# Kernel optimization log

Hardware: AMD Instinct MI355X
Metric: run time of the kernel (lower is better)

Reference implementation:

```python
"""Hybrid bidirectional encoder layer (parallel head groups, Hymba-style), applied to two request groups with the same weights.

Inputs:
  x_prompt (BATCH, SEQ, D_MODEL), x_sample (DEC_BATCH, DEC_SEQ, D_MODEL)
  c_prompt (BATCH, D_MODEL), c_sample (DEC_BATCH, D_MODEL)  per-sequence conditioning vectors
  per-layer weights stacked on a leading DEPTH axis.
Outputs: (y_prompt (BATCH, SEQ, D_MODEL), y_sample (DEC_BATCH, DEC_SEQ, D_MODEL)).

Per layer:
  adaLN: silu(c) @ w_ada + b_ada -> shift/scale/gate for the mixer and FFN sub-layers.
  mixer sub-layer: sandwich RMSNorm; one combined input projection whose columns are split into
    [pool channels | q low-rank latent | kv low-rank latent | shared rotary key];
    head group A: centred multi-scale mean pooling (windows 2,4,8,16) minus token, per-group linear, per-channel scale;
    head group B: bidirectional multi-head latent attention with decoupled rotary key;
    per-group output RMSNorm, concat, one output projection, post RMSNorm, gated residual add.
  FFN sub-layer: sandwich RMSNorm, adaLN modulation, SwiGLU, post RMSNorm, gated residual add.
"""
import jax, jax.numpy as jnp
from jax import lax

D_MODEL = 1024
BATCH = 8
SEQ = 8192
DEPTH = 1
DEC_BATCH = 1
DEC_SEQ = 16384

POOL_WIDTH = 256
POOL_WINDOWS = (2, 4, 8, 16)
N_POOL_GROUPS = 4
POOL_GROUP_DIM = POOL_WIDTH // N_POOL_GROUPS
N_HEADS = 6
QK_NOPE_DIM = 128
QK_ROPE_DIM = 64
QK_HEAD_DIM = QK_NOPE_DIM + QK_ROPE_DIM
V_HEAD_DIM = 128
ATTN_WIDTH = N_HEADS * V_HEAD_DIM
MIX_WIDTH = POOL_WIDTH + ATTN_WIDTH
Q_LORA_RANK = 384
KV_LORA_RANK = 256
IN_WIDTH = POOL_WIDTH + Q_LORA_RANK + KV_LORA_RANK + QK_ROPE_DIM
D_FF = -(-8 * D_MODEL // (3 * 256)) * 256
Q_BLOCK = 128
ROPE_THETA = 10000.0
EPS = 1e-6
N_MOD = 6


def rms_norm(x, g):
    xf = x.astype(jnp.float32)
    y = xf * lax.rsqrt(jnp.mean(xf * xf, axis=-1, keepdims=True) + EPS)
    return (y * g.astype(jnp.float32)).astype(x.dtype)


def rope_tables(S):
    inv_freq = ROPE_THETA ** (-jnp.arange(0, QK_ROPE_DIM, 2, dtype=jnp.float32) / QK_ROPE_DIM)
    ang = jnp.arange(S, dtype=jnp.float32)[:, None] * inv_freq[None, :]
    return jnp.cos(ang), jnp.sin(ang)


def apply_rope(x, cos, sin):
    half = QK_ROPE_DIM // 2
    x1, x2 = x[..., :half], x[..., half:]
    cos = cos.astype(x.dtype)
    sin = sin.astype(x.dtype)
    return jnp.concatenate([x1 * cos - x2 * sin, x2 * cos + x1 * sin], axis=-1)


def multiscale_pool(u, pool_w, pool_scale):
    B, S, _ = u.shape
    ug = u.astype(jnp.float32).reshape(B, S, N_POOL_GROUPS, POOL_GROUP_DIM)
    cs = jnp.concatenate([jnp.zeros((B, 1, N_POOL_GROUPS, POOL_GROUP_DIM), jnp.float32),
                          jnp.cumsum(ug, axis=1)], axis=1)
    t = jnp.arange(S)[:, None]
    w = jnp.array(POOL_WINDOWS, dtype=jnp.int32)[None, :]
    lo = jnp.clip(t - w // 2, 0, S)
    hi = jnp.clip(t + w - w // 2, 0, S)
    gidx = jnp.arange(N_POOL_GROUPS)[None, :]
    win_sum = cs[:, hi, gidx] - cs[:, lo, gidx]
    count = (hi - lo).astype(jnp.float32)[None, :, :, None]
    pooled = win_sum / count - ug
    mixed = jnp.einsum('bsgc,gcd->bsgd', pooled.astype(u.dtype), pool_w)
    return mixed.reshape(B, S, POOL_WIDTH) * pool_scale


def mla_attention(cq, ckv, k_pe, g_q_a, w_uq, g_kv_a, w_ukv):
    B, S, _ = cq.shape
    cos, sin = rope_tables(S)
    q = (rms_norm(cq, g_q_a) @ w_uq).reshape(B, S, N_HEADS, QK_HEAD_DIM)
    kv = (rms_norm(ckv, g_kv_a) @ w_ukv).reshape(B, S, N_HEADS, QK_NOPE_DIM + V_HEAD_DIM)
    scale = QK_HEAD_DIM ** -0.5
    q_nope = q[..., :QK_NOPE_DIM] * scale
    q_pe = apply_rope(q[..., QK_NOPE_DIM:], cos[:, None, :], sin[:, None, :]) * scale
    k_nope = kv[..., :QK_NOPE_DIM]
    v = kv[..., QK_NOPE_DIM:]
    k_rot = apply_rope(k_pe, cos, sin)
    nb = S // Q_BLOCK
    qn_b = q_nope.reshape(B, nb, Q_BLOCK, N_HEADS, QK_NOPE_DIM).transpose(1, 0, 2, 3, 4)
    qr_b = q_pe.reshape(B, nb, Q_BLOCK, N_HEADS, QK_ROPE_DIM).transpose(1, 0, 2, 3, 4)

    def block(args):
        qn, qr = args
        s = (jnp.einsum('bqhd,bkhd->bhqk', qn, k_nope)
             + jnp.einsum('bqhr,bkr->bhqk', qr, k_rot)).astype(jnp.float32)
        p = jax.nn.softmax(s, axis=-1).astype(v.dtype)
        return jnp.einsum('bhqk,bkhd->bqhd', p, v)

    o = lax.map(block, (qn_b, qr_b))
    return o.transpose(1, 0, 2, 3, 4).reshape(B, S, ATTN_WIDTH)


def encoder_layer(x, c, w_ada, b_ada, g_mix_pre, g_mix_post, w_in, pool_w, pool_scale,
                  g_q_a, w_uq, g_kv_a, w_ukv, g_pool_out, g_attn_out, w_out,
                  g_ffn_pre, g_ffn_post, w_gate, w_up, w_down):
    B, S, D = x.shape
    mod = (jax.nn.silu(c) @ w_ada + b_ada).reshape(B, N_MOD, 1, D)
    shift1, scale1, gate1 = mod[:, 0], mod[:, 1], mod[:, 2]
    shift2, scale2, gate2 = mod[:, 3], mod[:, 4], mod[:, 5]

    h = rms_norm(x, g_mix_pre) * (1 + scale1) + shift1
    z = h @ w_in
    u, cq, ckv, k_pe = jnp.split(
        z, [POOL_WIDTH, POOL_WIDTH + Q_LORA_RANK, POOL_WIDTH + Q_LORA_RANK + KV_LORA_RANK], axis=-1)
    pool_out = multiscale_pool(u, pool_w, pool_scale)
    attn_out = mla_attention(cq, ckv, k_pe, g_q_a, w_uq, g_kv_a, w_ukv)
    merged = jnp.concatenate([rms_norm(pool_out, g_pool_out),
                              rms_norm(attn_out, g_attn_out)], axis=-1) @ w_out
    x = x + gate1 * rms_norm(merged, g_mix_post)

    h = rms_norm(x, g_ffn_pre) * (1 + scale2) + shift2
    f = (jax.nn.silu(h @ w_gate) * (h @ w_up)) @ w_down
    return x + gate2 * rms_norm(f, g_ffn_post)


def setup_inputs(seed: int = 0) -> dict:
    key = jax.random.key(seed)
    ks = jax.random.split(key, 32)
    f32 = jnp.float32
    L = DEPTH

    def nrm(k, shape, scale):
        return jax.random.normal(k, shape, f32) * scale

    def gain(k, n):
        return 1.0 + 0.05 * jax.random.normal(k, (L, n), f32)

    return {
        'x_prompt': nrm(ks[0], (BATCH, SEQ, D_MODEL), 1.0),
        'x_sample': nrm(ks[1], (DEC_BATCH, DEC_SEQ, D_MODEL), 1.0),
        'c_prompt': nrm(ks[2], (BATCH, D_MODEL), 1.0),
        'c_sample': nrm(ks[3], (DEC_BATCH, D_MODEL), 1.0),
        'w_ada': nrm(ks[4], (L, D_MODEL, N_MOD * D_MODEL), D_MODEL ** -0.5),
        'b_ada': nrm(ks[5], (L, N_MOD * D_MODEL), 0.1),
        'g_mix_pre': gain(ks[6], D_MODEL),
        'g_mix_post': gain(ks[7], D_MODEL),
        'w_in': nrm(ks[8], (L, D_MODEL, IN_WIDTH), D_MODEL ** -0.5),
        'pool_w': nrm(ks[9], (L, N_POOL_GROUPS, POOL_GROUP_DIM, POOL_GROUP_DIM), POOL_GROUP_DIM ** -0.5),
        'pool_scale': gain(ks[10], POOL_WIDTH),
        'g_q_a': gain(ks[11], Q_LORA_RANK),
        'w_uq': nrm(ks[12], (L, Q_LORA_RANK, N_HEADS * QK_HEAD_DIM), Q_LORA_RANK ** -0.5),
        'g_kv_a': gain(ks[13], KV_LORA_RANK),
        'w_ukv': nrm(ks[14], (L, KV_LORA_RANK, N_HEADS * (QK_NOPE_DIM + V_HEAD_DIM)), KV_LORA_RANK ** -0.5),
        'g_pool_out': gain(ks[15], POOL_WIDTH),
        'g_attn_out': gain(ks[16], ATTN_WIDTH),
        'w_out': nrm(ks[17], (L, MIX_WIDTH, D_MODEL), MIX_WIDTH ** -0.5),
        'g_ffn_pre': gain(ks[18], D_MODEL),
        'g_ffn_post': gain(ks[19], D_MODEL),
        'w_gate': nrm(ks[20], (L, D_MODEL, D_FF), D_MODEL ** -0.5),
        'w_up': nrm(ks[21], (L, D_MODEL, D_FF), D_MODEL ** -0.5),
        'w_down': nrm(ks[22], (L, D_FF, D_MODEL), D_FF ** -0.5),
    }


def reference(x_prompt, x_sample, c_prompt, c_sample, w_ada, b_ada, g_mix_pre, g_mix_post,
              w_in, pool_w, pool_scale, g_q_a, w_uq, g_kv_a, w_ukv, g_pool_out, g_attn_out,
              w_out, g_ffn_pre, g_ffn_post, w_gate, w_up, w_down):
    def run(x, c):
        for l in range(DEPTH):
            x = encoder_layer(x, c, w_ada[l], b_ada[l], g_mix_pre[l], g_mix_post[l], w_in[l],
                              pool_w[l], pool_scale[l], g_q_a[l], w_uq[l], g_kv_a[l], w_ukv[l],
                              g_pool_out[l], g_attn_out[l], w_out[l], g_ffn_pre[l], g_ffn_post[l],
                              w_gate[l], w_up[l], w_down[l])
        return x

    y_prompt = run(x_prompt, c_prompt)
    y_sample = run(x_sample, c_sample)
    return (y_prompt, y_sample)
```

## Files before the change

### kernel.hip

```cpp
#include <hip/hip_runtime.h>
#include <hip/hip_cooperative_groups.h>
#include <cstdio>
#include <cstdint>
namespace cg = cooperative_groups;

#ifndef MK_PER_PHASE
#define MK_PER_PHASE 0
#endif

constexpr int DM = 1024, T_P = 65536, T_S = 16384, TT = T_P + T_S, SEQ_P = 8192, SEQ_S = 16384, NBATCH = 9;
constexpr int NH = 6, DQK = 192, DNOPE = 128, DROPE = 64, DV = 128, QLR = 384, KVLR = 256, DFF = 2816, POOLW = 256;
constexpr int LDQ_ = NH * DQK  , LDKV_ = NH * DNOPE  ;
constexpr float EPS = 1e-6f;
constexpr float QSCALE = 0.07216878364870322f * 1.4426950408889634f;

namespace pg8 {
#define PG8_LAS __attribute__((address_space(3)))
typedef unsigned short bf16_t;
typedef short bf16x8 __attribute__((ext_vector_type(8)));
typedef float f32x4 __attribute__((ext_vector_type(4)));
typedef unsigned u32x4 __attribute__((ext_vector_type(4)));
constexpr int BM = 256, BK = 64, HALF = 128, HTB = HALF * BK * 2  , STAGE_BYTES = 8 * HTB, NXCD = 8, WGM = 8;

__host__ __device__ __forceinline__ int lds_byte(int r, int c) { const int st = (r >> 4) * 2 + (c >> 5), rr = r & 15, cc = c & 31, ob = rr * 64 + cc * 2; return st * 1024 + (ob ^ (((ob >> 9) & 1) << 5)); }
// ... 472 lines not shown
#undef DMA_K
#undef DMA_KN
#undef DMA_KR
#undef DMA_V
#undef RESC
}
#undef KSWZ
#undef KRSWZ
#undef SBAR
}

constexpr int NWAVES = 8, NTHREADS = 512;
constexpr size_t MiB = 1u << 20;
constexpr size_t WS_SS = 0;
constexpr size_t WS_MOD = 2 * MiB;
constexpr size_t WS_ROPE = 3 * MiB;
constexpr size_t WS_WIN = 7 * MiB, WS_WUQ = 9 * MiB, WS_WUKV = 10 * MiB, WS_WOUT = 11 * MiB, WS_WGU = 13 * MiB, WS_WD = 24 * MiB;
constexpr size_t WS_HB = 32 * MiB;
constexpr size_t WS_U = 192 * MiB, WS_CQ = 232 * MiB, WS_CKV = 292 * MiB, WS_KR = 332 * MiB;
constexpr size_t WS_Q = 342 * MiB, WS_KN = 522 * MiB, WS_V = 642 * MiB, WS_MX = 762 * MiB, WS_END = 922 * MiB;
constexpr size_t WS_MG = WS_Q;
constexpr size_t WS_ACT = WS_U;
constexpr size_t WS_F = WS_V;
static_assert(WS_ACT + (size_t)TT * DFF * 2 <= WS_F && WS_F + (size_t)TT * DM * 2 <= WS_END && WS_WD + (size_t)DM * DFF * 2 <= WS_HB, "d_ws map");
constexpr int LDS_BYTES = 147456;
constexpr int MISC_OFF = 131072 + 320;
constexpr size_t WS_BAR = 1835008;

#define LAS __attribute__((address_space(3)))
typedef unsigned short bf16;
typedef float f32x4 __attribute__((ext_vector_type(4)));
typedef unsigned v4u __attribute__((ext_vector_type(4)));
typedef unsigned v2u __attribute__((ext_vector_type(2)));
__device__ __forceinline__ unsigned pkbf(float lo, float hi) { unsigned r; asm volatile("v_cvt_pk_bf16_f32 %0, %1, %2" : "=v"(r) : "v"(lo), "v"(hi)); return r; }
__device__ __forceinline__ float bf2f(unsigned short b) { return __uint_as_float((unsigned)b << 16); }
__device__ __forceinline__ float wave_sum(float v) {
#pragma unroll
    for (int o = 1; o < 64; o <<= 1) v += __shfl_xor(v, o);
    return v;
}

struct Params { const float* in[23]; float* out; unsigned char* ws; int ph_lo, ph_hi; };
enum { I_XP = 0, I_XS, I_CP, I_CS, I_WADA, I_BADA, I_GMIXPRE, I_GMIXPOST, I_WIN, I_POOLW, I_POOLSCALE, I_GQA, I_WUQ, I_GKVA, I_WUKV, I_GPOOLOUT, I_GATTNOUT, I_WOUT, I_GFFNPRE, I_GFFNPOST, I_WGATE, I_WUP, I_WDOWN };

struct WSrc { const float* p; int col; };
__device__ __forceinline__ WSrc wmap(const Params& a, int mat, int n) {
    if (mat == 0) {
        if (n >= 960) return {nullptr, 0};
        if (n < 896) return {a.in[I_WIN], n};
        const int pp = n - 896, ch = pp >> 5, w = pp & 31, nn = (w >> 2) & 1, i = 16 * ch + 4 * (w >> 3) + (w & 3); return {a.in[I_WIN], 896 + i + 32 * nn};
    } else if (mat == 1) {
        const int cc = n >> 5, w = n & 31; if (cc >= 36) return {nullptr, 0};
        const int h = cc / 6, j6 = cc - 6 * h;
        if (j6 < 4) return {a.in[I_WUQ], h * DQK + 32 * j6 + w};
        const int nn = (w >> 2) & 1, i = 16 * (j6 - 4) + 4 * (w >> 3) + (w & 3); return {a.in[I_WUQ], h * DQK + DNOPE + i + 32 * nn};
    } else if (mat == 2) return {a.in[I_WUKV], n};
    else if (mat == 3) return {a.in[I_WOUT], n};
    else if (mat == 4) { const int cc = n >> 5, w = n & 31, nn = w >> 4; return {nn ? a.in[I_WUP] : a.in[I_WGATE], 16 * cc + (w & 15)}; }
    return {a.in[I_WDOWN], n};
}
__device__ __forceinline__ float wgain(const Params& a, int mat, int k) {
    if (mat == 1) return a.in[I_GQA][k];
    if (mat == 2) return a.in[I_GKVA][k];
    if (mat == 3) return k < POOLW ? a.in[I_GPOOLOUT][k] : a.in[I_GATTNOUT][k - POOLW];
    return 1.0f;
}
__device__ __forceinline__ void p0_transpose_item(const Params& a, int mat, int K, int Nsrc, int Ndst, bf16* WT, LAS float* scr, int item, int lane) {
    const int nblk = Ndst / 32, kb = item / nblk, nb = item % nblk, k0 = 64 * kb, n0 = 32 * nb;
    const WSrc s = wmap(a, mat, n0 + (lane & 31));
#pragma unroll 8
    for (int i = 0; i < 32; ++i) { const int kk = 2 * i + (lane >> 5); scr[kk * 33 + (lane & 31)] = s.p ? s.p[(size_t)(k0 + kk) * Nsrc + s.col] * wgain(a, mat, k0 + kk) : 0.f; }
    asm volatile("s_waitcnt lgkmcnt(0)" ::: "memory");
    const int c = lane & 7;
#pragma unroll
    for (int j = 0; j < 4; ++j) { const int n = (lane >> 3) + 8 * j; const LAS float* sp = scr + (8 * c) * 33 + n;
        v4u o; o.x = pkbf(sp[0 * 33], sp[1 * 33]); o.y = pkbf(sp[2 * 33], sp[3 * 33]); o.z = pkbf(sp[4 * 33], sp[5 * 33]); o.w = pkbf(sp[6 * 33], sp[7 * 33]);
        *(v4u*)(WT + (size_t)(n0 + n) * K + k0 + 8 * c) = o; }
    asm volatile("s_waitcnt lgkmcnt(0)" ::: "memory");
}
__constant__ double INV_FREQ[32] = {1.0, 0.7498942093324559, 0.5623413251903491, 0.4216965034285822, 0.31622776601683794, 0.23713737056616552, 0.1778279410038923, 0.1333521432163324,
    0.1, 0.07498942093324558, 0.05623413251903491, 0.042169650342858224, 0.03162277660168379, 0.023713737056616554, 0.01778279410038923, 0.01333521432163324,
    0.01, 0.007498942093324558, 0.005623413251903491, 0.004216965034285823, 0.0031622776601683794, 0.0023713737056616554, 0.0017782794100389228, 0.001333521432163324,
    0.001, 0.0007498942093324559, 0.0005623413251903491, 0.00042169650342858224, 0.00031622776601683794, 0.00023713737056616554, 0.00017782794100389227, 0.0001333521432163324};
__device__ __forceinline__ void rope_entry(float* dst, int s, int i) {
    const double ang = (double)s * INV_FREQ[i];
    const double q = __builtin_rint(ang * 0.6366197723675814);
    double r = __builtin_fma(-q, 1.5707963267948966, ang); r = __builtin_fma(-q, 6.123233995736766e-17, r);
    const double r2 = r * r;
    const double sn = r * (1.0 + r2 * (-1.0 / 6 + r2 * (1.0 / 120 + r2 * (-1.0 / 5040 + r2 * (1.0 / 362880 + r2 * (-1.0 / 39916800 + r2 * (1.0 / 6227020800.0)))))));
    const double cn = 1.0 + r2 * (-0.5 + r2 * (1.0 / 24 + r2 * (-1.0 / 720 + r2 * (1.0 / 40320 + r2 * (-1.0 / 3628800 + r2 * (1.0 / 479001600 + r2 * (-1.0 / 87178291200.0)))))));
    const int qi = (int)((long long)q & 3);
    const double c = (qi == 0) ? cn : (qi == 1) ? -sn : (qi == 2) ? -cn : sn;
    const double sv = (qi == 0) ? sn : (qi == 1) ? cn : (qi == 2) ? -sn : -cn;
    dst[0] = (float)c; dst[1] = (float)sv;
}
__device__ __forceinline__ void p0a_prologue(const Params& a, LAS unsigned char* lds) {
    const int tid = threadIdx.x, lane = tid & 63, wave = __builtin_amdgcn_readfirstlane(tid >> 6);
    unsigned char* ws = a.ws;
    const int G = gridDim.x, gw = blockIdx.x * NWAVES + wave, NGW = G * NWAVES, gt = blockIdx.x * NTHREADS + tid, NGT = G * NTHREADS;
    { f32x4* z = (f32x4*)(ws + WS_SS); for (int i = gt; i < 5 * TT / 4; i += NGT) z[i] = (f32x4){0.f, 0.f, 0.f, 0.f}; }
    { float* rt = (float*)(ws + WS_ROPE); for (int i = gt; i < SEQ_S * 32; i += NGT) rope_entry(rt + 2 * (size_t)i, i >> 5, i & 31); }
    {
        LAS float* scr = (LAS float*)(lds + wave * 16384);
        constexpr int I0 = 16 * 32, I1 = 6 * 40, I2 = 4 * 48, I3 = 16 * 32, I4 = 16 * 176, I5 = 44 * 32;
        constexpr int NITEMS = I0 + I1 + I2 + I3 + I4 + I5;
        for (int it = gw; it < NITEMS; it += NGW) {
            int r = it;
            if (r < I0) { p0_transpose_item(a, 0, DM, 960, 1024, (bf16*)(ws + WS_WIN), scr, r, lane); continue; } r -= I0;
            if (r < I1) { p0_transpose_item(a, 1, QLR, LDQ_, 1280, (bf16*)(ws + WS_WUQ), scr, r, lane); continue; } r -= I1;
            if (r < I2) { p0_transpose_item(a, 2, KVLR, 1536, 1536, (bf16*)(ws + WS_WUKV), scr, r, lane); continue; } r -= I2;
            if (r < I3) { p0_transpose_item(a, 3, DM, DM, DM, (bf16*)(ws + WS_WOUT), scr, r, lane); continue; } r -= I3;
            if (r < I4) { p0_transpose_item(a, 4, DM, DFF, 2 * DFF, (bf16*)(ws + WS_WGU), scr, r, lane); continue; } r -= I4;
            p0_transpose_item(a, 5, DFF, DM, DM, (bf16*)(ws + WS_WD), scr, r, lane);
        }
    }
    __syncthreads();
    for (int bb = blockIdx.x; bb < 96; bb += G) {
        float accb[NBATCH];
#pragma unroll
        for (int b = 0; b < NBATCH; ++b) accb[b] = 0.f;
        const float* wa = a.in[I_WADA] + bb * 64 + lane;
        for (int k0 = wave * 128; k0 < wave * 128 + 128; k0 += 16) {
            float w[16];
#pragma unroll
            for (int kk = 0; kk < 16; ++kk) w[kk] = wa[(size_t)(k0 + kk) * 6144];
#pragma unroll
            for (int kk = 0; kk < 16; ++kk) {
#pragma unroll
                for (int b = 0; b < NBATCH; ++b) { const float c = (b < 8) ? a.in[I_CP][b * DM + k0 + kk] : a.in[I_CS][k0 + kk]; accb[b] += (c / (1.0f + __expf(-c))) * w[kk]; } }
        }
        LAS float* red = (LAS float*)lds;
#pragma unroll
        for (int b = 0; b < NBATCH; ++b) red[(wave * NBATCH + b) * 64 + lane] = accb[b];
        __syncthreads();
        for (int idx = tid; idx < NBATCH * 64; idx += NTHREADS) { const int b = idx >> 6, l = idx & 63; float s = a.in[I_BADA][bb * 64 + l];
#pragma unroll
            for (int w = 0; w < 8; ++w) s += red[(w * NBATCH + b) * 64 + l];
            ((float*)(ws + WS_MOD))[b * 6144 + bb * 64 + l] = s; }
        __syncthreads();
    }
}

__device__ __forceinline__ const float* xrow_ptr(const Params& a, int t) { return t < T_P ? a.in[I_XP] + (size_t)t * DM : a.in[I_XS] + (size_t)(t - T_P) * DM; }
__device__ __forceinline__ int batch_of(int t) { return t < T_P ? (t >> 13) : 8; }
__device__ __forceinline__ void st4bf(bf16* p, f32x4 v) { v2u w; w.x = pkbf(v[0], v[1]); w.y = pkbf(v[2], v[3]); *(v2u*)p = w; }
__device__ __forceinline__ f32x4 ld4bf(const bf16* p) { const v2u w = *(const v2u*)p; return (f32x4){__uint_as_float(w.x << 16), __uint_as_float(w.x & 0xffff0000u), __uint_as_float(w.y << 16), __uint_as_float(w.y & 0xffff0000u)}; }

__device__ __forceinline__ void wave_sum2(float& a, float& b) {
#pragma unroll
    for (int o = 1; o < 64; o <<= 1) { const float ta = __shfl_xor(a, o), tb = __shfl_xor(b, o); a += ta; b += tb; }
}
__device__ __forceinline__ float ssq4(f32x4 v) { return (v[0] * v[0] + v[1] * v[1]) + (v[2] * v[2] + v[3] * v[3]); }
#define ROWS_SETUP const int tid = threadIdx.x, lane = tid & 63, wave = __builtin_amdgcn_readfirstlane(tid >> 6); \
    const int NGW = gridDim.x * NWAVES, gw = blockIdx.x * NWAVES + wave, per = (((TT + NGW - 1) / NGW) + 1) & ~1, t_lo = gw * per, t_hi = min(TT, t_lo + per); (void)tid;
__device__ __forceinline__ void p0b_rows(const Params& a) {
    ROWS_SETUP
    const float* mod = (const float*)(a.ws + WS_MOD); bf16* HB = (bf16*)(a.ws + WS_HB);
    int bcur = -1; f32x4 A0[4], S1[4];
    for (int t = t_lo; t < t_hi; t += 2) {
        const int b = batch_of(t);
        if (b != bcur) { bcur = b;
#pragma unroll
            for (int j = 0; j < 4; ++j) { const int c = 4 * lane + 256 * j; const f32x4 g = *(const f32x4*)(a.in[I_GMIXPRE] + c), sc = *(const f32x4*)(mod + b * 6144 + 1024 + c);
                A0[j] = g * (sc + 1.0f); S1[j] = *(const f32x4*)(mod + b * 6144 + c); } }
        const f32x4* xr = (const f32x4*)xrow_ptr(a, t) + lane; f32x4 v[2][4]; float s0 = 0.f, s1 = 0.f;
#pragma unroll
        for (int j = 0; j < 4; ++j) { v[0][j] = xr[64 * j]; v[1][j] = xr[256 + 64 * j]; }
#pragma unroll
        for (int j = 0; j < 4; ++j) { s0 += ssq4(v[0][j]); s1 += ssq4(v[1][j]); }
        wave_sum2(s0, s1);
        const float r0 = 1.0f / sqrtf(s0 * (1.0f / DM) + EPS), r1 = 1.0f / sqrtf(s1 * (1.0f / DM) + EPS);
#pragma unroll
        for (int j = 0; j < 4; ++j) { st4bf(HB + (size_t)t * DM + 4 * lane + 256 * j, v[0][j] * r0 * A0[j] + S1[j]); st4bf(HB + (size_t)(t + 1) * DM + 4 * lane + 256 * j, v[1][j] * r1 * A0[j] + S1[j]); }
    }
}
__device__ __forceinline__ void p6_rows(const Params& a) {
    ROWS_SETUP
    const float* mod = (const float*)(a.ws + WS_MOD); bf16* HB = (bf16*)(a.ws + WS_HB); const bf16* MG = (const bf16*)(a.ws + WS_MG);
    const float* ssm = (const float*)(a.ws + WS_SS) + 3 * (size_t)TT;
    int bcur = -1; f32x4 A1[4], B2[4], S2[4];
    for (int t = t_lo; t < t_hi; t += 2) {
        const int b = batch_of(t);
        if (b != bcur) { bcur = b;
#pragma unroll
            for (int j = 0; j < 4; ++j) { const int c = 4 * lane + 256 * j;
                A1[j] = *(const f32x4*)(mod + b * 6144 + 2048 + c) * *(const f32x4*)(a.in[I_GMIXPOST] + c);
                B2[j] = *(const f32x4*)(a.in[I_GFFNPRE] + c) * (*(const f32x4*)(mod + b * 6144 + 4096 + c) + 1.0f);
                S2[j] = *(const f32x4*)(mod + b * 6144 + 3072 + c); } }
        const float rm0 = 1.0f / sqrtf(ssm[t] * (1.0f / DM) + EPS), rm1 = 1.0f / sqrtf(ssm[t + 1] * (1.0f / DM) + EPS);
        const f32x4* xr = (const f32x4*)xrow_ptr(a, t) + lane; f32x4 v[2][4], mg[2][4]; float s0 = 0.f, s1 = 0.f;
#pragma unroll
        for (int j = 0; j < 4; ++j) { v[0][j] = xr[64 * j]; v[1][j] = xr[256 + 64 * j];
            mg[0][j] = ld4bf(MG + (size_t)t * DM + 4 * lane + 256 * j); mg[1][j] = ld4bf(MG + (size_t)(t + 1) * DM + 4 * lane + 256 * j); }
#pragma unroll
        for (int j = 0; j < 4; ++j) { v[0][j] = v[0][j] + A1[j] * (mg[0][j] * rm0); v[1][j] = v[1][j] + A1[j] * (mg[1][j] * rm1); s0 += ssq4(v[0][j]); s1 += ssq4(v[1][j]); }
        wave_sum2(s0, s1);
        const float r0 = 1.0f / sqrtf(s0 * (1.0f / DM) + EPS), r1 = 1.0f / sqrtf(s1 * (1.0f / DM) + EPS);
        f32x4* orow = (f32x4*)(a.out + (size_t)t * DM) + lane;
#pragma unroll
        for (int j = 0; j < 4; ++j) { orow[64 * j] = v[0][j]; orow[256 + 64 * j] = v[1][j];
            st4bf(HB + (size_t)t * DM + 4 * lane + 256 * j, v[0][j] * r0 * B2[j] + S2[j]); st4bf(HB + (size_t)(t + 1) * DM + 4 * lane + 256 * j, v[1][j] * r1 * B2[j] + S2[j]); }
    }
}
__device__ __forceinline__ void p9_rows(const Params& a) {
    ROWS_SETUP
    const float* mod = (const float*)(a.ws + WS_MOD); const bf16* FB = (const bf16*)(a.ws + WS_F);
    const float* ssf = (const float*)(a.ws + WS_SS) + 4 * (size_t)TT;
    int bcur = -1; f32x4 A2[4];
    for (int t = t_lo; t < t_hi; t += 2) {
        const int b = batch_of(t);
        if (b != bcur) { bcur = b;
#pragma unroll
            for (int j = 0; j < 4; ++j) { const int c = 4 * lane + 256 * j; A2[j] = *(const f32x4*)(mod + b * 6144 + 5120 + c) * *(const f32x4*)(a.in[I_GFFNPOST] + c); } }
        const float rf0 = 1.0f / sqrtf(ssf[t] * (1.0f / DM) + EPS), rf1 = 1.0f / sqrtf(ssf[t + 1] * (1.0f / DM) + EPS);
        f32x4* orow = (f32x4*)(a.out + (size_t)t * DM) + lane; f32x4 x1[2][4], f[2][4];
#pragma unroll
        for (int j = 0; j < 4; ++j) { x1[0][j] = orow[64 * j]; x1[1][j] = orow[256 + 64 * j];
            f[0][j] = ld4bf(FB + (size_t)t * DM + 4 * lane + 256 * j); f[1][j] = ld4bf(FB + (size_t)(t + 1) * DM + 4 * lane + 256 * j); }
#pragma unroll
        for (int j = 0; j < 4; ++j) { orow[64 * j] = x1[0][j] + A2[j] * (f[0][j] * rf0); orow[256 + 64 * j] = x1[1][j] + A2[j] * (f[1][j] * rf1); }
    }
}
#undef ROWS_SETUP

__device__ __forceinline__ void pool_phase(const Params& a, LAS unsigned char* lds) {
    const int tid = threadIdx.x, lane = tid & 63, wave = __builtin_amdgcn_readfirstlane(tid >> 6);
    const bf16* U = (const bf16*)(a.ws + WS_U); bf16* MX = (bf16*)(a.ws + WS_MX); const float* ssa = (const float*)(a.ws + WS_SS) + 2 * (size_t)TT;
    LAS float* ps = (LAS float*)lds;
    LAS float* ssl = (LAS float*)(lds + 65536);
    LAS unsigned char* us = lds + 65536 + 1024;
    const int g = wave & 3, half = wave >> 2, d = lane;
    float wreg[64];
#pragma unroll
    for (int c = 0; c < 64; ++c) wreg[c] = a.in[I_POOLW][g * 4096 + c * 64 + d];
    const float pscale = a.in[I_POOLSCALE][64 * g + d];
    for (int tile = blockIdx.x; tile < TT / 64; tile += gridDim.x) {
        const int t0 = tile * 64, sb = t0 < T_P ? (t0 & ~(SEQ_P - 1)) : T_P, se = t0 < T_P ? sb + SEQ_P : TT;
#pragma unroll
        for (int it = 0; it < 5; ++it) { const int idx = tid + NTHREADS * it, rl = idx >> 5, ch8 = idx & 31, tr = t0 - 8 + rl;
            if (tr >= sb && tr < se) *(LAS v4u*)(us + rl * 512 + ch8 * 16) = *(const v4u*)(U + (size_t)tr * POOLW + ch8 * 8); }
        __syncthreads();
#pragma unroll 1
        for (int it = 0; it < 4; ++it) {
            const int idx = tid + NTHREADS * it, tl = idx >> 5, ch8 = idx & 31, t = t0 + tl, w = 2 << (ch8 >> 3);
            const int lo = max(t - (w >> 1), sb), hi = min(t + w - (w >> 1), se);
            float sum[8];
#pragma unroll
            for (int e = 0; e < 8; ++e) sum[e] = 0.f;
            for (int j = lo; j < hi; ++j) { const v4u q = *(const LAS v4u*)(us + (j - t0 + 8) * 512 + ch8 * 16);
#pragma unroll
                for (int e = 0; e < 4; ++e) { sum[2 * e] += __uint_as_float(q[e] << 16); sum[2 * e + 1] += __uint_as_float(q[e] & 0xffff0000u); } }
            const v4u q = *(const LAS v4u*)(us + (tl + 8) * 512 + ch8 * 16); const float inv = 1.0f / (float)(hi - lo);
            f32x4 o0, o1;
#pragma unroll
            for (int e = 0; e < 2; ++e) { o0[2 * e] = sum[2 * e] * inv - __uint_as_float(q[e] << 16); o0[2 * e + 1] = sum[2 * e + 1] * inv - __uint_as_float(q[e] & 0xffff0000u);
                o1[2 * e] = sum[4 + 2 * e] * inv - __uint_as_float(q[2 + e] << 16); o1[2 * e + 1] = sum[5 + 2 * e] * inv - __uint_as_float(q[2 + e] & 0xffff0000u); }
            *(LAS f32x4*)(ps + tl * 256 + ch8 * 8) = o0; *(LAS f32x4*)(ps + tl * 256 + ch8 * 8 + 4) = o1;
        }
        __syncthreads();
        float o[32];
#pragma unroll
        for (int tt = 0; tt < 32; ++tt) { const int tl = half * 32 + tt; float acc = 0.f;
#pragma unroll
            for (int c4 = 0; c4 < 16; ++c4) { const f32x4 pv = *(const LAS f32x4*)(ps + tl * 256 + g * 64 + c4 * 4);
                acc += pv[0] * wreg[4 * c4] + pv[1] * wreg[4 * c4 + 1] + pv[2] * wreg[4 * c4 + 2] + pv[3] * wreg[4 * c4 + 3]; }
            o[tt] = acc * pscale; const float s = wave_sum(o[tt] * o[tt]);
            if (lane == 0) ssl[g * 64 + tl] = s; }
        __syncthreads();
#pragma unroll
        for (int tt = 0; tt < 32; ++tt) { const int tl = half * 32 + tt, t = t0 + tl;
            const float f = sqrtf(ssa[t] * (1.0f / (NH * DV)) + EPS) / sqrtf(((ssl[tl] + ssl[64 + tl]) + (ssl[128 + tl] + ssl[192 + tl])) * (1.0f / POOLW) + EPS);
            MX[(size_t)t * DM + 64 * g + d] = (bf16)(pkbf(o[tt] * f, 0.f) & 0xffffu); }
        __syncthreads();
    }
}
#define XB_TMO      128
#define XB_XCNT(j)  (256  + 64 * (j))
#define XB_XSUB(j)  (1280 + 64 * (j))
#define XB_XGEN(j)  (2304 + 64 * (j))
#define XB_TOP      3328
#define XB_TOPGEN   3392
#define XCD_BAR_WORDS 3456
#define XB_SPIN_CAP (1u << 18)

__device__ __forceinline__ unsigned xb_ld(unsigned* p)              { return __hip_atomic_load(p, __ATOMIC_RELAXED, __HIP_MEMORY_SCOPE_AGENT); }
__device__ __forceinline__ unsigned xb_add(unsigned* p, unsigned v) { return __hip_atomic_fetch_add(p, v, __ATOMIC_RELAXED, __HIP_MEMORY_SCOPE_AGENT); }
__device__ __forceinline__ unsigned xb_xcc_id() { return (unsigned)__builtin_amdgcn_s_getreg((3 << 11) | 20) & 0xFu; }
#define XB_SPIN(cond, bar) do { unsigned _sp = 0; while (cond) { __builtin_amdgcn_s_sleep(1); \
    if ((++_sp & 255u) == 0u) { if (xb_ld(&(bar)[XB_TMO])) break; if (_sp > XB_SPIN_CAP) { atomicAdd(&(bar)[XB_TMO], 1u); break; } } } } while (0)

struct XcdBarrier {
    unsigned* bar; unsigned x;
    volatile LAS unsigned* st;
};

__device__ __forceinline__ XcdBarrier xcd_barrier_post(unsigned* bar, volatile LAS unsigned* st) {
    XcdBarrier b; b.bar = bar; b.x = xb_xcc_id(); b.st = st;
    if (threadIdx.x == 0) (void)xb_add(&bar[XB_XCNT(b.x)], 1u);
    return b;
}
__device__ __forceinline__ void xcd_barrier_complete(unsigned* bar, unsigned x, unsigned& nloc, unsigned& nx) {
    const unsigned G = gridDim.x * gridDim.y * gridDim.z;
    unsigned sum, cnt, mine, sp = 0u;
    for (;;) {
        sum = 0u; cnt = 0u; mine = 0u;
#pragma unroll
        for (unsigned j = 0; j < 16; ++j) { const unsigned c = xb_ld(&bar[XB_XCNT(j)]); sum += c; cnt += (c > 0u) ? 1u : 0u; mine = (j == x) ? c : mine; }
        if (sum == G) break;
        __builtin_amdgcn_s_sleep(1);
        if ((++sp & 255u) == 0u) { if (xb_ld(&bar[XB_TMO])) break; if (sp > XB_SPIN_CAP) { atomicAdd(&bar[XB_TMO], 1u); break; } }
    }
    nloc = mine > 0u ? mine : 1u; nx = cnt > 0u ? cnt : 1u;
}

__device__ __forceinline__ void xcd_barrier(const XcdBarrier& b) {
    asm volatile("s_waitcnt vmcnt(0)" ::: "memory");
    __syncthreads();
    if (threadIdx.x == 0) {
        unsigned* bar = b.bar;
        __builtin_amdgcn_s_waitcnt(0);
        unsigned nloc = b.st[0], nx = b.st[1];
        if (nloc == 0u) { xcd_barrier_complete(bar, b.x, nloc, nx); b.st[0] = nloc; b.st[1] = nx; }
        const unsigned old = xb_add(&bar[XB_XSUB(b.x)], 1u);
        const unsigned gen = old / nloc;
        if (old + 1u == (gen + 1u) * nloc) {
            __builtin_amdgcn_fence(__ATOMIC_RELEASE, "agent");
            asm volatile("s_waitcnt vmcnt(0)" ::: "memory");
            const unsigned og = xb_add(&bar[XB_TOP], 1u);
            const unsigned tg = og / nx;
            if (og + 1u == (tg + 1u) * nx) xb_add(&bar[XB_TOPGEN], 1u);
            else XB_SPIN(xb_ld(&bar[XB_TOPGEN]) == tg, bar);
            __builtin_amdgcn_fence(__ATOMIC_ACQUIRE, "agent");
            xb_add(&bar[XB_XGEN(b.x)], 1u);
            asm volatile("s_waitcnt vmcnt(0)" ::: "memory");
        } else {
            XB_SPIN(xb_ld(&bar[XB_XGEN(b.x)]) == gen, bar);
            __builtin_amdgcn_fence(__ATOMIC_ACQUIRE, "agent");
            asm volatile("s_waitcnt vmcnt(0)" ::: "memory");
        }
    }
    __syncthreads();
}

constexpr int N_PHASES = 10;
__device__ __forceinline__ void attn_phase(const Params& a, unsigned char* lds) {
    const att::bf16_t* Q = (const att::bf16_t*)(a.ws + WS_Q); const att::bf16_t* KN = (const att::bf16_t*)(a.ws + WS_KN); const att::bf16_t* KR = (const att::bf16_t*)(a.ws + WS_KR);
    const att::bf16_t* V = (const att::bf16_t*)(a.ws + WS_V); att::bf16_t* MX = (att::bf16_t*)(a.ws + WS_MX); float* ssa = (float*)(a.ws + WS_SS) + 2 * (size_t)TT;
    const int G = gridDim.x;
    const int x = blockIdx.x & 7, cu = blockIdx.x >> 3;
    const int ns = x < 4 ? 2 : 1, np = x < 4 ? 5 : 7, p0 = x < 4 ? 5 * x : 20 + 7 * (x - 4);
    const int nunits = (G == 256) ? ns + np : ((TT / 256) * NH - (int)blockIdx.x + G - 1) / G;
    for (int i = 0; i < nunits; ++i) {
        int row0, k0, h, seq;
        if (G == 256) {
            if (i < ns) { h = x < 4 ? x : 4 + ((x - 4) >> 1); const int qb = x < 4 ? cu + 32 * i : ((x - 4) & 1) * 32 + cu; row0 = T_P + qb * 256; k0 = T_P; seq = SEQ_S; }
            else { const int p = p0 + (i - ns), sq = p / NH; h = p - sq * NH; row0 = sq * SEQ_P + cu * 256; k0 = sq * SEQ_P; seq = SEQ_P; }
        } else { const int uidx = blockIdx.x + i * G, rb = uidx / NH; h = uidx - rb * NH; row0 = rb * 256; k0 = row0 < T_P ? (row0 & ~(SEQ_P - 1)) : T_P; seq = row0 < T_P ? SEQ_P : SEQ_S; }
        att::attn_unit(Q + (size_t)row0 * LDQ_ + h * DQK, KN + (size_t)k0 * LDKV_ + h * DNOPE, KR + (size_t)k0 * DROPE, V + (size_t)k0 * LDKV_ + h * DV,
                       MX + (size_t)row0 * DM + POOLW + h * DV, ssa + row0, seq, (char*)lds);
    }
}

__global__ void __launch_bounds__(NTHREADS, 2) enc_fwd(Params a) {
    extern __shared__ __attribute__((aligned(16))) unsigned char lds_raw[];
    LAS unsigned char* lds = (LAS unsigned char*)lds_raw;
    const int lo = a.ph_lo, hi = a.ph_hi, G = gridDim.x;
    unsigned char* ws = a.ws;
    float* SS = (float*)(ws + WS_SS);
#define IN(k) (lo <= (k) && (k) < hi)
    unsigned* barw = (unsigned*)(ws + WS_BAR);
    volatile LAS unsigned* MISC = (volatile LAS unsigned*)(lds + MISC_OFF);
    if (threadIdx.x < 16) MISC[threadIdx.x] = 0u;
    if (IN(0) && IN(1) && blockIdx.x == 0) for (int i = threadIdx.x; i < XCD_BAR_WORDS; i += NTHREADS) barw[i] = 0u;
    __syncthreads();
    XcdBarrier xb; xb.bar = barw; xb.x = 0; xb.st = MISC + 8;
#define SEAM(k) do { if (IN(k) && IN((k) + 1)) { if ((k) == 0) { cg::this_grid().sync(); xb = xcd_barrier_post(barw, MISC + 8); } else xcd_barrier(xb); } } while (0)
    if (IN(0)) { p0a_prologue(a, lds); } SEAM(0);
    if (IN(1)) { p0b_rows(a); } SEAM(1);
    if (IN(2)) {
        pg8::Gemm g{(const pg8::bf16_t*)(ws + WS_HB), (const pg8::bf16_t*)(ws + WS_WIN), TT, 1024, DM}; pg8::StaticOrder S; S.init(TT, 1024, G, (int)blockIdx.x);
        pg8::EpiZ E{(pg8::bf16_t*)(ws + WS_U), (pg8::bf16_t*)(ws + WS_CQ), (pg8::bf16_t*)(ws + WS_CKV), (pg8::bf16_t*)(ws + WS_KR), SS, SS + TT, (const float*)(ws + WS_ROPE)};
        pg8::gemm_phase<pg8::EpiZ, pg8::StaticOrder, true, true>(lds, g, S, E);
    } SEAM(2);
    if (IN(3)) {
        { pg8::Gemm g{(const pg8::bf16_t*)(ws + WS_CQ), (const pg8::bf16_t*)(ws + WS_WUQ), TT, 1280, QLR}; pg8::StaticOrder S; S.init(TT, 1280, G, (int)blockIdx.x);
          pg8::EpiQ E{(pg8::bf16_t*)(ws + WS_Q), SS, (const float*)(ws + WS_ROPE)};
          pg8::gemm_phase<pg8::EpiQ, pg8::StaticOrder, true, true>(lds, g, S, E); }
        { pg8::Gemm g{(const pg8::bf16_t*)(ws + WS_CKV), (const pg8::bf16_t*)(ws + WS_WUKV), TT, 1536, KVLR}; pg8::StaticOrder S; S.init(TT, 1536, G, (int)blockIdx.x);
          pg8::EpiKV E{(pg8::bf16_t*)(ws + WS_KN), (pg8::bf16_t*)(ws + WS_V), SS + TT};
          pg8::gemm_phase<pg8::EpiKV, pg8::StaticOrder, true, true>(lds, g, S, E); }
    } SEAM(3);
    if (IN(4)) { attn_phase(a, lds_raw); } SEAM(4);
    if (IN(5)) { pool_phase(a, lds); } SEAM(5);
    if (IN(6)) {
        pg8::Gemm g{(const pg8::bf16_t*)(ws + WS_MX), (const pg8::bf16_t*)(ws + WS_WOUT), TT, DM, DM}; pg8::StaticOrder S; S.init(TT, DM, G, (int)blockIdx.x);
        pg8::EpiRowScaleSS E{(pg8::bf16_t*)(ws + WS_MG), SS + 2 * (size_t)TT, 1.0f / (NH * DV), SS + 3 * (size_t)TT};
        pg8::gemm_phase<pg8::EpiRowScaleSS, pg8::StaticOrder, true, true>(lds, g, S, E);
    } SEAM(6);
    if (IN(7)) { p6_rows(a); } SEAM(7);
    if (IN(8)) {
        pg8::Gemm g{(const pg8::bf16_t*)(ws + WS_HB), (const pg8::bf16_t*)(ws + WS_WGU), TT, 2 * DFF, DM}; pg8::StaticOrder S; S.init(TT, 2 * DFF, G, (int)blockIdx.x);
        pg8::EpiGU E{(pg8::bf16_t*)(ws + WS_ACT)};
        pg8::gemm_phase<pg8::EpiGU, pg8::StaticOrder, true, true>(lds, g, S, E);
    } SEAM(8);
    if (IN(9)) {
        pg8::Gemm g{(const pg8::bf16_t*)(ws + WS_ACT), (const pg8::bf16_t*)(ws + WS_WD), TT, DM, DFF}; pg8::StaticOrder S; S.init(TT, DM, G, (int)blockIdx.x);
        pg8::EpiRowScaleSS E{(pg8::bf16_t*)(ws + WS_F), nullptr, 0.f, SS + 4 * (size_t)TT};
        pg8::gemm_phase<pg8::EpiRowScaleSS, pg8::StaticOrder, true, true>(lds, g, S, E);
    } SEAM(9);
    if (IN(10)) { p9_rows(a); }
#undef IN
#undef SEAM
}

extern "C" void kernel_launch(void* const* d_in, const int* in_sizes, int n_in, void* d_out, int out_size, void* d_ws, size_t ws_size, hipStream_t stream) {
    static int grid = 0;
    if (grid == 0) {
        if (n_in != 23 || out_size != TT * DM || ws_size < WS_END) { fprintf(stderr, "kernel_launch: unexpected shapes: n_in %d out %d ws %zu (need %zu)\n", n_in, out_size, ws_size, (size_t)WS_END); grid = -1; return; }
        int dev = 0, cus = 0, per_cu = 0;
        if (hipGetDevice(&dev) != hipSuccess || hipDeviceGetAttribute(&cus, hipDeviceAttributeMultiprocessorCount, dev) != hipSuccess) { grid = -1; return; }
        if (hipFuncSetAttribute((const void*)enc_fwd, hipFuncAttributeMaxDynamicSharedMemorySize, LDS_BYTES) != hipSuccess) { fprintf(stderr, "kernel_launch: hipFuncSetAttribute failed\n"); grid = -1; return; }
        if (hipOccupancyMaxActiveBlocksPerMultiprocessor(&per_cu, (const void*)enc_fwd, NTHREADS, LDS_BYTES) != hipSuccess || per_cu < 1) per_cu = 1;
        (void)hipGetLastError();
        grid = cus;
    }
    if (grid < 0) return;
    Params p{};
    for (int i = 0; i < 23; ++i) p.in[i] = (const float*)d_in[i];
    p.out = (float*)d_out; p.ws = (unsigned char*)d_ws;
#if MK_PER_PHASE
    for (int ph = 0; ph <= N_PHASES; ++ph) { p.ph_lo = ph; p.ph_hi = ph + 1; hipLaunchKernelGGL(enc_fwd, dim3(grid), dim3(NTHREADS), LDS_BYTES, stream, p); }
#else
    p.ph_lo = 0; p.ph_hi = N_PHASES + 1;
    void* args[] = {&p};
    hipError_t e = hipLaunchCooperativeKernel((const void*)enc_fwd, dim3(grid), dim3(NTHREADS), args, LDS_BYTES, stream);
    if (e != hipSuccess) fprintf(stderr, "kernel_launch: cooperative launch failed: %s (grid %d)\n", hipGetErrorString(e), grid);
#endif
}
```

Measured before the change: 5.733 ms.

## Split FFN rows into halves and overlap row-wise phases with GEMMs

Result: no change. 5.684 ms (-0.8%).

```diff
diff --git a/kernel.hip b/kernel.hip
--- a/kernel.hip
+++ b/kernel.hip
@@ -648,8 +648,9 @@
 }
 __device__ __forceinline__ float ssq4(f32x4 v) { return (v[0] * v[0] + v[1] * v[1]) + (v[2] * v[2] + v[3] * v[3]); }
 #define ROWS_SETUP const int tid = threadIdx.x, lane = tid & 63, wave = __builtin_amdgcn_readfirstlane(tid >> 6); \
-    const int NGW = gridDim.x * NWAVES, gw = blockIdx.x * NWAVES + wave, per = (((TT + NGW - 1) / NGW) + 1) & ~1, t_lo = gw * per, t_hi = min(TT, t_lo + per); (void)tid;
+    const int NGW = gridDim.x * NWAVES, gw = blockIdx.x * NWAVES + wave, per = ((((R1 - R0) + NGW - 1) / NGW) + 1) & ~1, t_lo = R0 + gw * per, t_hi = min(R1, t_lo + per); (void)tid;
 __device__ __forceinline__ void p0b_rows(const Params& a) {
+    constexpr int R0 = 0, R1 = TT;
     ROWS_SETUP
     const float* mod = (const float*)(a.ws + WS_MOD); bf16* HB = (bf16*)(a.ws + WS_HB);
     int bcur = -1; f32x4 A0[4], S1[4];
@@ -670,7 +671,7 @@
         for (int j = 0; j < 4; ++j) { st4bf(HB + (size_t)t * DM + 4 * lane + 256 * j, v[0][j] * r0 * A0[j] + S1[j]); st4bf(HB + (size_t)(t + 1) * DM + 4 * lane + 256 * j, v[1][j] * r1 * A0[j] + S1[j]); }
     }
 }
-__device__ __forceinline__ void p6_rows(const Params& a) {
+__device__ __forceinline__ void p6_rows(const Params& a, int R0, int R1) {
     ROWS_SETUP
     const float* mod = (const float*)(a.ws + WS_MOD); bf16* HB = (bf16*)(a.ws + WS_HB); const bf16* MG = (const bf16*)(a.ws + WS_MG);
     const float* ssm = (const float*)(a.ws + WS_SS) + 3 * (size_t)TT;
@@ -698,7 +699,7 @@
             st4bf(HB + (size_t)t * DM + 4 * lane + 256 * j, v[0][j] * r0 * B2[j] + S2[j]); st4bf(HB + (size_t)(t + 1) * DM + 4 * lane + 256 * j, v[1][j] * r1 * B2[j] + S2[j]); }
     }
 }
-__device__ __forceinline__ void p9_rows(const Params& a) {
+__device__ __forceinline__ void p9_rows(const Params& a, int R0, int R1) {
     ROWS_SETUP
     const float* mod = (const float*)(a.ws + WS_MOD); const bf16* FB = (const bf16*)(a.ws + WS_F);
     const float* ssf = (const float*)(a.ws + WS_SS) + 4 * (size_t)TT;
@@ -838,7 +839,7 @@
     __syncthreads();
 }
 
-constexpr int N_PHASES = 10;
+constexpr int N_PHASES = 11;
 __device__ __forceinline__ void attn_phase(const Params& a, unsigned char* lds) {
     const att::bf16_t* Q = (const att::bf16_t*)(a.ws + WS_Q); const att::bf16_t* KN = (const att::bf16_t*)(a.ws + WS_KN); const att::bf16_t* KR = (const att::bf16_t*)(a.ws + WS_KR);
     const att::bf16_t* V = (const att::bf16_t*)(a.ws + WS_V); att::bf16_t* MX = (att::bf16_t*)(a.ws + WS_MX); float* ssa = (float*)(a.ws + WS_SS) + 2 * (size_t)TT;
@@ -856,6 +857,15 @@
                        MX + (size_t)row0 * DM + POOLW + h * DV, ssa + row0, seq, (char*)lds);
     }
 }
+
+
+constexpr int H_SPLIT = 128 * 256;
+template <int WHICH> struct HookOrder : pg8::StaticOrder {
+    const Params* ap; int tpm, tpn, R0, R1;
+    __device__ __forceinline__ void done(const pg8::Unit& u) const {
+        if (u.pm == tpm && u.pn == tpn) { if (WHICH == 0) p6_rows(*ap, R0, R1); else p9_rows(*ap, R0, R1); asm volatile("s_waitcnt vmcnt(0)" ::: "memory"); }
+    }
+};
 
 __global__ void __launch_bounds__(NTHREADS, 2) enc_fwd(Params a) {
     extern __shared__ __attribute__((aligned(16))) unsigned char lds_raw[];
@@ -893,18 +903,30 @@
         pg8::EpiRowScaleSS E{(pg8::bf16_t*)(ws + WS_MG), SS + 2 * (size_t)TT, 1.0f / (NH * DV), SS + 3 * (size_t)TT};
         pg8::gemm_phase<pg8::EpiRowScaleSS, pg8::StaticOrder, true, true>(lds, g, S, E);
     } SEAM(6);
-    if (IN(7)) { p6_rows(a); } SEAM(7);
+    if (IN(7)) { p6_rows(a, 0, H_SPLIT); } SEAM(7);
     if (IN(8)) {
-        pg8::Gemm g{(const pg8::bf16_t*)(ws + WS_HB), (const pg8::bf16_t*)(ws + WS_WGU), TT, 2 * DFF, DM}; pg8::StaticOrder S; S.init(TT, 2 * DFF, G, (int)blockIdx.x);
+        pg8::Gemm g{(const pg8::bf16_t*)(ws + WS_HB), (const pg8::bf16_t*)(ws + WS_WGU), H_SPLIT, 2 * DFF, DM};
+        HookOrder<0> S; S.init(H_SPLIT, 2 * DFF, G, (int)blockIdx.x); S.ap = &a; S.R0 = H_SPLIT; S.R1 = TT;
+        { pg8::Unit tu; const int nfull = S.nwg / G; if (nfull > 0 && S.next((int)blockIdx.x % nfull, tu)) { S.tpm = tu.pm; S.tpn = tu.pn; } else { S.tpm = -1; S.tpn = -1; p6_rows(a, H_SPLIT, TT); } }
         pg8::EpiGU E{(pg8::bf16_t*)(ws + WS_ACT)};
-        pg8::gemm_phase<pg8::EpiGU, pg8::StaticOrder, true, true>(lds, g, S, E);
+        pg8::gemm_phase<pg8::EpiGU, HookOrder<0>, true, true>(lds, g, S, E);
     } SEAM(8);
     if (IN(9)) {
-        pg8::Gemm g{(const pg8::bf16_t*)(ws + WS_ACT), (const pg8::bf16_t*)(ws + WS_WD), TT, DM, DFF}; pg8::StaticOrder S; S.init(TT, DM, G, (int)blockIdx.x);
-        pg8::EpiRowScaleSS E{(pg8::bf16_t*)(ws + WS_F), nullptr, 0.f, SS + 4 * (size_t)TT};
-        pg8::gemm_phase<pg8::EpiRowScaleSS, pg8::StaticOrder, true, true>(lds, g, S, E);
+        { pg8::Gemm g{(const pg8::bf16_t*)(ws + WS_HB) + (size_t)H_SPLIT * DM, (const pg8::bf16_t*)(ws + WS_WGU), TT - H_SPLIT, 2 * DFF, DM}; pg8::StaticOrder S; S.init(TT - H_SPLIT, 2 * DFF, G, (int)blockIdx.x);
+          pg8::EpiGU E{(pg8::bf16_t*)(ws + WS_ACT) + (size_t)H_SPLIT * DFF};
+          pg8::gemm_phase<pg8::EpiGU, pg8::StaticOrder, true, true>(lds, g, S, E); }
+        { pg8::Gemm g{(const pg8::bf16_t*)(ws + WS_ACT), (const pg8::bf16_t*)(ws + WS_WD), H_SPLIT, DM, DFF}; pg8::StaticOrder S; S.init(H_SPLIT, DM, G, (int)blockIdx.x);
+          pg8::EpiRowScaleSS E{(pg8::bf16_t*)(ws + WS_F), nullptr, 0.f, SS + 4 * (size_t)TT};
+          pg8::gemm_phase<pg8::EpiRowScaleSS, pg8::StaticOrder, true, true>(lds, g, S, E); }
     } SEAM(9);
-    if (IN(10)) { p9_rows(a); }
+    if (IN(10)) {
+        pg8::Gemm g{(const pg8::bf16_t*)(ws + WS_ACT) + (size_t)H_SPLIT * DFF, (const pg8::bf16_t*)(ws + WS_WD), TT - H_SPLIT, DM, DFF};
+        HookOrder<1> S; S.init(TT - H_SPLIT, DM, G, (int)blockIdx.x); S.ap = &a; S.R0 = 0; S.R1 = H_SPLIT;
+        { pg8::Unit tu; const int nfull = S.nwg / G; if (nfull > 0 && S.next((int)blockIdx.x % nfull, tu)) { S.tpm = tu.pm; S.tpn = tu.pn; } else { S.tpm = -1; S.tpn = -1; p9_rows(a, 0, H_SPLIT); } }
+        pg8::EpiRowScaleSS E{(pg8::bf16_t*)(ws + WS_F) + (size_t)H_SPLIT * DM, nullptr, 0.f, SS + 4 * (size_t)TT + H_SPLIT};
+        pg8::gemm_phase<pg8::EpiRowScaleSS, HookOrder<1>, true, true>(lds, g, S, E);
+    } SEAM(10);
+    if (IN(11)) { p9_rows(a, H_SPLIT, TT); }
 #undef IN
 #undef SEAM
 }
```
